# Optimization experiments

Measured on AMD Instinct MI355X. Metric: run time of the kernel, lower is better.

## Reference

```python
import jax, jax.numpy as jnp
from jax import lax


D_MODEL = 1024
BATCH = 16
SEQ = 2048
DEPTH = 4

N_EVEN = (DEPTH + 1) // 2
N_ODD = DEPTH // 2
HEAD_DIM = 64
EPS = 1e-6

A_WIDTH = D_MODEL // 2
A_EXPAND = 128
A_HEADS = A_WIDTH // A_EXPAND
A_HEAD_V = A_WIDTH // A_HEADS
A_CHUNK = 32

B_WIDTH = D_MODEL - A_WIDTH
B_HEADS = B_WIDTH // HEAD_DIM
DILATED_PATTERNS = ((128, 1), (512, 4), (2048, 16))
B_QBLOCK = 128
EVEN_IN = 4 * A_WIDTH + 3 * B_WIDTH

C_HEADS = D_MODEL // HEAD_DIM
C_KV_HEADS = 4
C_GROUP = C_HEADS // C_KV_HEADS
C_KV_WIDTH = C_KV_HEADS * HEAD_DIM
CMP_LEN = 32
CMP_STRIDE = 16
CMP_HIDDEN = 2 * HEAD_DIM
SLC_BLOCK = 64
SLC_TOPN = 8
SLC_QBLOCK = 32
WIN = 512
WIN_QBLOCK = 128
ODD_IN = D_MODEL + 6 * C_KV_WIDTH + 3 * C_HEADS

D_FF = -(-8 * D_MODEL // (3 * 256)) * 256


def rms_norm(x, g):
    xf = x.astype(jnp.float32)
    y = xf * lax.rsqrt(jnp.mean(xf * xf, axis=-1, keepdims=True) + EPS)
    return (y * g.astype(jnp.float32)).astype(x.dtype)


def alibi_slopes(n):
    return 2.0 ** (-8.0 * jnp.arange(1, n + 1, dtype=jnp.float32) / n)


def hgrn2(q, f_logit, v, gate, lb, o_gain):
    Bn, S, _ = q.shape
    f32 = jnp.float32
    f = lb + (1.0 - lb) * jax.nn.sigmoid(f_logit.astype(f32))
    log_f = jnp.log(f)
    k = 1.0 - f
    q = jax.nn.silu(q.astype(f32))
    v = v.astype(f32)
    n_chunk = S // A_CHUNK

    def chunks(t, d):
        return t.reshape(Bn, n_chunk, A_CHUNK, A_HEADS, d).transpose(1, 0, 3, 2, 4)

    qc, kc, lc = chunks(q, A_EXPAND), chunks(k, A_EXPAND), chunks(log_f, A_EXPAND)
    vc = chunks(v, A_HEAD_V)
    causal = jnp.tril(jnp.ones((A_CHUNK, A_CHUNK), dtype=bool))[:, :, None]

    def step(state, inp):
        qb, kb, vb, lf = inp
        b = jnp.cumsum(lf, axis=-2)
        b_last = b[..., -1:, :]
        diff = b[..., :, None, :] - b[..., None, :, :]
        decay = jnp.exp(jnp.where(causal, diff, -jnp.inf))
        scores = jnp.einsum('bhtk,bhsk,bhtsk->bhts', qb, kb, decay)
        out = (jnp.einsum('bhts,bhsv->bhtv', scores, vb)
               + jnp.einsum('bhtk,bhkv->bhtv', qb * jnp.exp(b), state))
        new_state = (jnp.exp(b_last)[..., 0, :, None] * state
                     + jnp.einsum('bhsk,bhsv->bhkv', kb * jnp.exp(b_last - b), vb))
        return new_state, out

    state0 = jnp.zeros((Bn, A_HEADS, A_EXPAND, A_HEAD_V), f32)
    _, o = lax.scan(step, state0, (qc, kc, vc, lc))
    o = o.transpose(1, 0, 3, 2, 4).reshape(Bn, S, A_HEADS, A_HEAD_V)
    o = o * lax.rsqrt(jnp.mean(o * o, axis=-1, keepdims=True) + EPS)
    return o.reshape(Bn, S, A_WIDTH) * o_gain.astype(f32) * jax.nn.silu(gate.astype(f32))


def dilated_branch(q, k, v, window, dilation, slopes):
    Bn, H, S, dh = q.shape
    L = S // dilation
    w = window // dilation
    qb = min(B_QBLOCK, L)
    nb = L // qb

    def sub(t):
        return t.reshape(Bn, H, L, dilation, dh).transpose(0, 1, 3, 2, 4)

    pad = ((0, 0), (0, 0), (0, 0), (w, 0), (0, 0))
    kp = jnp.pad(sub(k), pad)
    vp = jnp.pad(sub(v), pad)
    kidx = jnp.arange(nb)[:, None] * qb + jnp.arange(qb + w)[None, :]
    k_band = kp[:, :, :, kidx]
    v_band = vp[:, :, :, kidx]
    q_blk = sub(q).reshape(Bn, H, dilation, nb, qb, dh)
    j = jnp.arange(qb)[:, None] - jnp.arange(qb + w)[None, :] + w
    valid = (j >= 0) & (j <= w) & (kidx[:, None, :] >= w)
    s = (jnp.einsum('bhrnqd,bhrnkd->bhrnqk', q_blk, k_band) * dh ** -0.5
         - slopes[:, None, None, None, None] * (j * dilation).astype(jnp.float32))
    s = jnp.where(valid, s, -jnp.inf)
    m = jnp.max(s, axis=-1, keepdims=True)
    e = jnp.exp(s - m)
    l = jnp.sum(e, axis=-1, keepdims=True)
    o = jnp.einsum('bhrnqk,bhrnkd->bhrnqd', e, v_band) / l
    lse = (m + jnp.log(l))[..., 0]
    o = o.reshape(Bn, H, dilation, L, dh).transpose(0, 1, 3, 2, 4).reshape(Bn, H, S, dh)
    lse = lse.reshape(Bn, H, dilation, L).transpose(0, 1, 3, 2).reshape(Bn, H, S)
    return o, lse


def hybrid_mixer(h, w_in, lb, o_gain, q_gain, k_gain, w_out):
    Bn, S, _ = h.shape
    dt = h.dtype
    proj = h @ w_in
    split_at = [A_WIDTH * i for i in range(1, 5)] + [4 * A_WIDTH + B_WIDTH * i for i in range(1, 3)]
    a_q, a_f, a_i, a_g, b_q, b_k, b_v = jnp.split(proj, split_at, axis=-1)
    a_out = hgrn2(a_q, a_f, a_i, a_g, lb, o_gain)

    def heads(t):
        return t.reshape(Bn, S, B_HEADS, HEAD_DIM).transpose(0, 2, 1, 3).astype(jnp.float32)

    q = rms_norm(heads(b_q), q_gain)
    k = rms_norm(heads(b_k), k_gain)
    v = heads(b_v)
    slopes = alibi_slopes(B_HEADS)
    outs, lses = zip(*[dilated_branch(q, k, v, win, dil, slopes) for (win, dil) in DILATED_PATTERNS])
    wts = jax.nn.softmax(jnp.stack(lses), axis=0)
    b_out = jnp.einsum('nbhs,nbhsd->bshd', wts, jnp.stack(outs)).reshape(Bn, S, B_WIDTH)
    mixed = jnp.concatenate([a_out, b_out], axis=-1).astype(dt)
    return mixed @ w_out


def nsa_mixer(h, w_in, q_gain, k_gain, cmp_pe, cmp_w1, cmp_w2, w_out):
    Bn, S, _ = h.shape
    dt = h.dtype
    f32 = jnp.float32
    scale = HEAD_DIM ** -0.5
    proj = h @ w_in
    q, kc, vc, ks, vs, kw, vw, g = jnp.split(
        proj, [D_MODEL + C_KV_WIDTH * i for i in range(7)], axis=-1)
    q = rms_norm(q.reshape(Bn, S, C_KV_HEADS, C_GROUP, HEAD_DIM)
                 .transpose(0, 2, 3, 1, 4).astype(f32), q_gain)

    def kv_heads(t):
        return t.reshape(Bn, S, C_KV_HEADS, HEAD_DIM).transpose(0, 2, 1, 3).astype(f32)

    kc, vc, ks, vs, kw, vw = (kv_heads(t) for t in (kc, vc, ks, vs, kw, vw))
    ks = rms_norm(ks, k_gain[1])
    kw = rms_norm(kw, k_gain[2])
    gates = jax.nn.sigmoid(g.astype(f32)).reshape(Bn, S, 3, C_KV_HEADS, C_GROUP).transpose(2, 0, 3, 4, 1)[..., None]
    slopes = alibi_slopes(C_HEADS).reshape(C_KV_HEADS, C_GROUP)
    pos = jnp.arange(S)

    n_cmp = (S - CMP_LEN) // CMP_STRIDE + 1
    cidx = jnp.arange(n_cmp)[:, None] * CMP_STRIDE + jnp.arange(CMP_LEN)[None, :]

    def compress(t, pe, w1, w2):
        blocks = t[:, :, cidx] + pe.astype(f32)
        blocks = blocks.reshape(Bn, C_KV_HEADS, n_cmp, CMP_LEN * HEAD_DIM)
        return jax.nn.silu(blocks @ w1.astype(f32)) @ w2.astype(f32)

    k_cmp = rms_norm(compress(kc, cmp_pe[0], cmp_w1[0], cmp_w2[0]), k_gain[0])
    v_cmp = compress(vc, cmp_pe[1], cmp_w1[1], cmp_w2[1])
    dist_c = (pos[:, None] - cidx[:, -1][None, :]).astype(f32)
    s_c = (jnp.einsum('bgjtd,bgnd->bgjtn', q, k_cmp) * scale
           - slopes[None, :, :, None, None] * dist_c)
    s_c = jnp.where(dist_c >= 0, s_c, -jnp.inf)
    m_c = jnp.max(s_c, axis=-1, keepdims=True)
    e_c = jnp.exp(s_c - jnp.where(jnp.isfinite(m_c), m_c, 0.0))
    l_c = jnp.sum(e_c, axis=-1, keepdims=True)
    p_c = e_c / jnp.where(l_c > 0, l_c, 1.0)
    o_cmp = jnp.einsum('bgjtn,bgnd->bgjtd', p_c, v_cmp)

    n_slc = S // SLC_BLOCK
    blk = jnp.arange(n_slc)
    c_start = cidx[:, 0]
    overlap = ((c_start[:, None] < (blk[None, :] + 1) * SLC_BLOCK)
               & (c_start[:, None] + CMP_LEN > blk[None, :] * SLC_BLOCK)).astype(f32)
    importance = jnp.einsum('bgjtn,nm->bgtm', p_c, overlap)
    cur = (pos // SLC_BLOCK)[:, None]
    forced = (blk[None, :] == 0) | (blk[None, :] == cur) | (blk[None, :] == cur - 1)
    score = jnp.where(blk[None, :] > cur, -jnp.inf, jnp.where(forced, jnp.inf, importance))
    n_top = min(SLC_TOPN, n_slc)
    top_s, top_i = lax.top_k(score, n_top)
    top_ok = top_s > -jnp.inf
    k_blocks = ks.reshape(Bn, C_KV_HEADS, n_slc, SLC_BLOCK, HEAD_DIM)
    v_blocks = vs.reshape(Bn, C_KV_HEADS, n_slc, SLC_BLOCK, HEAD_DIM)
    gather = jax.vmap(jax.vmap(lambda tb, idx: tb[idx]))
    n_sel_keys = n_top * SLC_BLOCK

    def sel_block(args):
        qb, ib, okb, tb = args
        kg = gather(k_blocks, ib).reshape(Bn, C_KV_HEADS, SLC_QBLOCK, n_sel_keys, HEAD_DIM)
        vg = gather(v_blocks, ib).reshape(Bn, C_KV_HEADS, SLC_QBLOCK, n_sel_keys, HEAD_DIM)
        kpos = (ib[..., None] * SLC_BLOCK + jnp.arange(SLC_BLOCK)).reshape(Bn, C_KV_HEADS, SLC_QBLOCK, n_sel_keys)
        ok = jnp.broadcast_to(okb[..., None], ib.shape + (SLC_BLOCK,)).reshape(Bn, C_KV_HEADS, SLC_QBLOCK, n_sel_keys)
        dist = tb[:, None] - kpos
        valid = (dist >= 0) & ok
        s = (jnp.einsum('bgjqd,bgqmd->bgjqm', qb, kg) * scale
             - slopes[None, :, :, None, None] * dist[:, :, None].astype(f32))
        s = jnp.where(valid[:, :, None], s, -jnp.inf)
        return jnp.einsum('bgjqm,bgqmd->bgjqd', jax.nn.softmax(s, axis=-1), vg)

    n_qb = S // SLC_QBLOCK
    q_r = q.reshape(Bn, C_KV_HEADS, C_GROUP, n_qb, SLC_QBLOCK, HEAD_DIM).transpose(3, 0, 1, 2, 4, 5)
    i_r = top_i.reshape(Bn, C_KV_HEADS, n_qb, SLC_QBLOCK, n_top).transpose(2, 0, 1, 3, 4)
    ok_r = top_ok.reshape(Bn, C_KV_HEADS, n_qb, SLC_QBLOCK, n_top).transpose(2, 0, 1, 3, 4)
    t_r = pos.reshape(n_qb, SLC_QBLOCK)
    o_slc = lax.map(sel_block, (q_r, i_r, ok_r, t_r)).transpose(1, 2, 3, 0, 4, 5).reshape(
        Bn, C_KV_HEADS, C_GROUP, S, HEAD_DIM)

    pad = ((0, 0), (0, 0), (WIN, 0), (0, 0))
    kw_p = jnp.pad(kw, pad)
    vw_p = jnp.pad(vw, pad)
    band = jnp.arange(WIN_QBLOCK + WIN)

    def win_block(args):
        qb, start = args
        kb = lax.dynamic_slice_in_dim(kw_p, start, WIN_QBLOCK + WIN, axis=2)
        vb = lax.dynamic_slice_in_dim(vw_p, start, WIN_QBLOCK + WIN, axis=2)
        qpos = start + jnp.arange(WIN_QBLOCK)
        kpos = start - WIN + band
        dist = qpos[:, None] - kpos[None, :]
        valid = (dist >= 0) & (dist < WIN) & (kpos[None, :] >= 0)
        s = (jnp.einsum('bgjqd,bgkd->bgjqk', qb, kb) * scale
             - slopes[None, :, :, None, None] * dist.astype(f32))
        s = jnp.where(valid, s, -jnp.inf)
        return jnp.einsum('bgjqk,bgkd->bgjqd', jax.nn.softmax(s, axis=-1), vb)

    n_wb = S // WIN_QBLOCK
    q_w = q.reshape(Bn, C_KV_HEADS, C_GROUP, n_wb, WIN_QBLOCK, HEAD_DIM).transpose(3, 0, 1, 2, 4, 5)
    starts = jnp.arange(n_wb) * WIN_QBLOCK
    o_win = lax.map(win_block, (q_w, starts)).transpose(1, 2, 3, 0, 4, 5).reshape(
        Bn, C_KV_HEADS, C_GROUP, S, HEAD_DIM)

# ... rest of the reference not shown
```

## Files before the change

kernel.hip:

```cpp
#include <hip/hip_runtime.h>
#include <hip/hip_cooperative_groups.h>
#include <cstdio>
#include <cstdint>
#include <cstring>
namespace cg = cooperative_groups;

typedef unsigned short u16;
using bf16x8 = __attribute__((ext_vector_type(8))) short;
using f32x16 = __attribute__((ext_vector_type(16))) float;
using u32x4v = __attribute__((ext_vector_type(4))) unsigned;
#define DI __device__ __forceinline__
#define MFMA32(a, b, c) __builtin_amdgcn_mfma_f32_32x32x16_bf16((a), (b), (c), 0, 0, 0)

#ifndef MK_MULTI
#define MK_MULTI 0
#endif

constexpr int T_ = 32768, S_ = 2048;
constexpr float EPSF = 1e-6f;
constexpr float LOG2E = 1.4426950408889634f, LN2 = 0.6931471805599453f;
constexpr int LD_EVEN = 3584, LD_ODD = 2816, DFF = 2816;
constexpr int NT = 512;
#define LAS __attribute__((address_space(3)))
using f32x4v = __attribute__((ext_vector_type(4))) float;
// ... 201 lines not shown
    unsigned _o0 = vo0, _o1 = vo1; asm volatile("" : "+v"(_o0), "+v"(_o1)); \
    __builtin_amdgcn_global_load_lds((const unsigned*)(_g + _o0), (LAS unsigned*)((P) + tid * 16), 16, 0, 0); \
    __builtin_amdgcn_global_load_lds((const unsigned*)(_g + _o1), (LAS unsigned*)((P) + tid * 16 + 8192), 16, 0, 0); } while (0)
#define LDA(dst, b, h) _Pragma("unroll") for (int m = 0; m < 4; ++m) _Pragma("unroll") for (int k = 0; k < 2; ++k) \
    dst[m][k] = *(const bf16x8*)(SA_(b, h) + lds_byte(wr * 64 + m * 16 + fr, k * 32 + fq * 8))
#define LDB(dst, b, h) _Pragma("unroll") for (int n = 0; n < 2; ++n) _Pragma("unroll") for (int k = 0; k < 2; ++k) \
    dst[n][k] = *(const bf16x8*)(SB_(b, h) + lds_byte(wc * 32 + n * 16 + fr, k * 32 + fq * 8))
#define MMA(ai, bj, At_, Bx_) do { __builtin_amdgcn_s_setprio(1); \
    _Pragma("unroll") for (int m = 0; m < 4; ++m) _Pragma("unroll") for (int n = 0; n < 2; ++n) _Pragma("unroll") for (int k = 0; k < 2; ++k) \
      acc[ai][bj][m][n] = __builtin_amdgcn_mfma_f32_16x16x32_bf16(Bx_[n][k], At_[m][k], acc[ai][bj][m][n], 0, 0, 0); \
    __builtin_amdgcn_s_setprio(0); } while (0)
#define WAIT_V(n) asm volatile("s_waitcnt vmcnt(" #n ")" ::: "memory")
#define WAIT_L(n) asm volatile("s_waitcnt lgkmcnt(" #n ")" ::: "memory")
#define BAR __builtin_amdgcn_s_barrier()
#define SCHED __builtin_amdgcn_sched_barrier(0)
  for (int it = 0;; ++it) {
    const long L = (long)it * gridDim.x + blockIdx.x;
    if (L >= nwg) break;
    int wgid = (int)L;
    { const int q = nwg / 8, r = nwg % 8, xcd = wgid % 8, off = wgid / 8; wgid = (xcd < r ? xcd * (q + 1) : r * (q + 1) + (xcd - r) * q) + off; }
    const int nig = 8 * nN, gid = wgid / nig, fm = gid * 8, gsz = (nM - fm) < 8 ? (nM - fm) : 8;
    const int pm = fm + ((wgid % nig) % gsz), pn = (wgid % nig) / gsz;
    const int brow = pm * 256, bcol = pn * 256;
    f32x4v acc[2][2][4][2];
#pragma unroll
    for (int a = 0; a < 2; ++a)
#pragma unroll
      for (int b = 0; b < 2; ++b)
#pragma unroll
        for (int m = 0; m < 4; ++m)
#pragma unroll
          for (int n = 0; n < 2; ++n) acc[a][b][m][n] = (f32x4v){0.f, 0.f, 0.f, 0.f};
    bf16x8 At[4][2], B0[2][2], B1[2][2];
    __syncthreads();
    STAGE(SB_(0, 0), Bt, bcol, 0); STAGE(SA_(0, 0), A, brow, 0);
    STAGE(SB_(0, 1), Bt, bcol + 128, 0); STAGE(SA_(0, 1), A, brow + 128, 0);
    if (wr == 1) BAR;
    WAIT_V(4); BAR;
    STAGE(SB_(1, 0), Bt, bcol, 1); STAGE(SA_(1, 0), A, brow, 1); STAGE(SB_(1, 1), Bt, bcol + 128, 1);
    WAIT_V(6); BAR;
    for (int t = 0; t < nt - 2; t += 2) {
      LDB(B0, 0, 0); SCHED; LDA(At, 0, 0); STAGE(SA_(1, 1), A, brow + 128, t + 1);
      WAIT_L(8); BAR; WAIT_L(0); MMA(0, 0, At, B0); BAR; SCHED;
      LDB(B1, 0, 1); STAGE(SB_(0, 0), Bt, bcol, t + 2);
      BAR; WAIT_L(0); MMA(0, 1, At, B1); BAR;
      LDA(At, 0, 1); STAGE(SA_(0, 0), A, brow, t + 2);
      BAR; WAIT_L(0); MMA(1, 0, At, B0); BAR; SCHED;
      STAGE(SB_(0, 1), Bt, bcol + 128, t + 2);
      WAIT_V(6); BAR; MMA(1, 1, At, B1); BAR;
      LDB(B0, 1, 0); SCHED; LDA(At, 1, 0); STAGE(SA_(0, 1), A, brow + 128, t + 2);
      WAIT_L(8); BAR; WAIT_L(0); MMA(0, 0, At, B0); BAR; SCHED;
      LDB(B1, 1, 1); STAGE(SB_(1, 0), Bt, bcol, t + 3);
      BAR; WAIT_L(0); MMA(0, 1, At, B1); BAR;
      LDA(At, 1, 1); STAGE(SA_(1, 0), A, brow, t + 3);
      BAR; WAIT_L(0); MMA(1, 0, At, B0); BAR; SCHED;
      STAGE(SB_(1, 1), Bt, bcol + 128, t + 3);
      WAIT_V(6); BAR; MMA(1, 1, At, B1); BAR;
    }
    { LDB(B0, 0, 0); LDA(At, 0, 0); STAGE(SA_(1, 1), A, brow + 128, nt - 1);
      BAR; WAIT_L(0); MMA(0, 0, At, B0); BAR;
      LDB(B1, 0, 1); BAR; WAIT_L(0); MMA(0, 1, At, B1); BAR;
      LDA(At, 0, 1); WAIT_V(4); BAR; WAIT_L(0); MMA(1, 0, At, B0); MMA(1, 1, At, B1); BAR; }
    { LDB(B0, 1, 0); LDA(At, 1, 0); WAIT_V(2); BAR; WAIT_L(0); MMA(0, 0, At, B0); BAR;
      LDB(B1, 1, 1); WAIT_V(0); BAR; WAIT_L(0); MMA(0, 1, At, B1); BAR;
      LDA(At, 1, 1); BAR; WAIT_L(0); MMA(1, 0, At, B0); MMA(1, 1, At, B1); BAR; }
    if (wr == 0) BAR;
    int tid2 = tid; asm volatile("" : "+v"(tid2));
    const int fr2 = tid2 & 15, fq2 = (tid2 >> 4) & 3, wc2 = (tid2 >> 6) & 3, wr2 = tid2 >> 8;
#pragma unroll
    for (int ai = 0; ai < 2; ++ai)
#pragma unroll
      for (int m = 0; m < 4; ++m) {
        const size_t row = (size_t)(brow + ai * 128 + wr2 * 64 + m * 16 + fr2);
#pragma unroll
        for (int bj = 0; bj < 2; ++bj) {
          const int cb = bcol + bj * 128 + wc2 * 32 + fq2 * 4;
          if (EPI == 0) {
#pragma unroll
            for (int n = 0; n < 2; ++n) {
              uint2 o; o.x = pack2(acc[ai][bj][m][n][0], acc[ai][bj][m][n][1]); o.y = pack2(acc[ai][bj][m][n][2], acc[ai][bj][m][n][3]);
              *(uint2*)(outb + row * ldc + cb + n * 16) = o;
            }
          } else if (EPI == 1) {
#pragma unroll
            for (int n = 0; n < 2; ++n) {
              const size_t idx = row * 1024 + cb + n * 16;
              const f32x4v r4 = *(const f32x4v*)(res + idx);
              *(f32x4v*)(outf + idx) = r4 + acc[ai][bj][m][n];
            }
          } else {
            const f32x4v gv = acc[ai][bj][m][0], uv = acc[ai][bj][m][1];
            uint2 o; o.x = pack2(fsilu(gv[0]) * uv[0], fsilu(gv[1]) * uv[1]); o.y = pack2(fsilu(gv[2]) * uv[2], fsilu(gv[3]) * uv[3]);
            *(uint2*)(outb + row * DFF + ((bcol + bj * 128 + wc2 * 32) >> 1) + fq2 * 4) = o;
          }
        }
      }
  }
  __syncthreads();
#undef SA_
#undef SB_
#undef STAGE
#undef LDA
#undef LDB
#undef MMA
}

#define MFMA16(a, b, c) __builtin_amdgcn_mfma_f32_16x16x32_bf16((a), (b), (c), 0, 0, 0)
DI void hgrn_item(const Params& p, int li, int item, char* smem) {
  u16* Qt = (u16*)smem;
  u16* Kt = Qt + 16 * 136;
  u16* Kh = Kt + 16 * 136;
  u16* Vt = Kh + 128 * 24;
  float* Pc = (float*)(Vt + 32 * 24);
// ... 101 lines not shown
    uint4 raw = *(const uint4*)(qrow + kk * 16 + hh * 8);
    unpack8(raw, f[kk]);
#pragma unroll
    for (int j = 0; j < 8; ++j) ss += f[kk][j] * f[kk][j];
  }
  ss += __shfl_xor(ss, 32);
  const float rs = rsqrtf(ss * (1.f / 64.f) + EPSF) * (0.125f * LOG2E);
#pragma unroll
  for (int kk = 0; kk < 4; ++kk) {
#pragma unroll
    for (int j = 0; j < 8; ++j) f[kk][j] *= rs * gain[kk * 16 + hh * 8 + j];
    qf[kk] = as_bf16x8(pack8(f[kk]));
  }
}

template <int NTH> struct KVRegs { u32x4v k[512 / NTH]; u32x4v v[512 / NTH]; };
template <int NTH>
DI void kv_load(int tid, const u16* kb, const u16* vb, size_t stride, int r0, int rlo, int rhi, KVRegs<NTH>& rg) {
  const int dp = tid & 7;
#pragma unroll
  for (int j = 0; j < 512 / NTH; ++j) {
    const int r = r0 + (tid >> 3) + (NTH / 8) * j;
    u32x4v kv = {0u, 0u, 0u, 0u}, vv = {0u, 0u, 0u, 0u};
    if (r >= rlo && r < rhi) { kv = *(const u32x4v*)(kb + (size_t)r * stride + dp * 8); vv = *(const u32x4v*)(vb + (size_t)r * stride + dp * 8); }
    rg.k[j] = kv; rg.v[j] = vv;
  }
}
template <int NTH>
DI void kv_store(int tid, const KVRegs<NTH>& rg, const float* __restrict__ kgain, u16* Ks, u16* Vts) {
  const int dp = tid & 7;
#pragma unroll
  for (int j = 0; j < 512 / NTH; ++j) {
    const int key = (tid >> 3) + (NTH / 8) * j;
    uint4 kv = make_uint4(rg.k[j][0], rg.k[j][1], rg.k[j][2], rg.k[j][3]);
    const u32x4v vv = rg.v[j];
    if (kgain) {
      float f[8]; unpack8(kv, f);
      float ss = 0.f;
#pragma unroll
      for (int e = 0; e < 8; ++e) ss += f[e] * f[e];
      ss += __shfl_xor(ss, 1); ss += __shfl_xor(ss, 2); ss += __shfl_xor(ss, 4);
      const float rs = rsqrtf(ss * (1.f / 64.f) + EPSF);
#pragma unroll
      for (int e = 0; e < 8; ++e) f[e] *= rs * kgain[dp * 8 + e];
      kv = pack8(f);
    }
    *(uint4*)(Ks + key * 72 + dp * 8) = kv;
    u16* vd = Vts + (dp * 8) * 72 + key;
    vd[0 * 72] = (u16)(vv[0] & 0xffffu); vd[1 * 72] = (u16)(vv[0] >> 16);
    vd[2 * 72] = (u16)(vv[1] & 0xffffu); vd[3 * 72] = (u16)(vv[1] >> 16);
    vd[4 * 72] = (u16)(vv[2] & 0xffffu); vd[5 * 72] = (u16)(vv[2] >> 16);
    vd[6 * 72] = (u16)(vv[3] & 0xffffu); vd[7 * 72] = (u16)(vv[3] >> 16);
  }
}

DI void score_stage(const bf16x8 (&qf)[4], const u16* Ks, int lane, float sk, float sb, int lower, int lim, f32x16 (&s)[2], float& mx) {
  const int lr = lane & 31, hh = lane >> 5;
#pragma unroll
  for (int sub = 0; sub < 2; ++sub) {
#pragma unroll
    for (int i = 0; i < 16; ++i) s[sub][i] = fmaf(sk, (float)(sub * 32 + (i & 3) + 8 * (i >> 2)), sb);
#pragma unroll
    for (int kk = 0; kk < 4; ++kk) {
      bf16x8 kf = *(const bf16x8*)(Ks + (sub * 32 + lr) * 72 + kk * 16 + hh * 8);
      s[sub] = MFMA32(kf, qf[kk], s[sub]);
    }
  }
// ... 17 lines not shown
  mx = fmaxf(mx, __shfl_xor(mx, 32));
}

DI void pv_stage(const f32x16 (&s)[2], const u16* Vts, f32x16 (&o)[2], int lane) {
  const int lr = lane & 31, hh = lane >> 5;
#pragma unroll
  for (int sub = 0; sub < 2; ++sub)
#pragma unroll
    for (int st = 0; st < 2; ++st) {
      uint4 pk;
      pk.x = pack2(s[sub][8 * st + 0], s[sub][8 * st + 1]); pk.y = pack2(s[sub][8 * st + 2], s[sub][8 * st + 3]);
      pk.z = pack2(s[sub][8 * st + 4], s[sub][8 * st + 5]); pk.w = pack2(s[sub][8 * st + 6], s[sub][8 * st + 7]);
      const bf16x8 pf = as_bf16x8(pk);
#pragma unroll
      for (int dt = 0; dt < 2; ++dt) {
        const u16* vp = Vts + (dt * 32 + lr) * 72 + sub * 32 + 16 * st + 4 * hh;
        const uint2 lo = *(const uint2*)vp, hi = *(const uint2*)(vp + 8);
        const bf16x8 vf = as_bf16x8(make_uint4(lo.x, lo.y, hi.x, hi.y));
        o[dt] = MFMA32(vf, pf, o[dt]);
      }
    }
}

DI void flash_stage(const bf16x8 (&qf)[4], const u16* Ks, const u16* Vts, f32x16 (&o)[2], float& m, float& l, int lane,
                    float sk, float sb, int lower, int lim) {
  f32x16 s[2]; float mx;
  score_stage(qf, Ks, lane, sk, sb, lower, lim, s, mx);
  const float mn = fmaxf(m, mx);
  const float alpha = fexp2(m - mn);
  const bool same = (mn == m);
  m = mn;
// ... 4 lines not shown
    for (int i = 0; i < 16; ++i) { const float pv = fexp2(s[sub][i] - mn); s[sub][i] = pv; ls += pv; }
  l = l * alpha + ls;
  if (!__all(same)) {
#pragma unroll
    for (int dt = 0; dt < 2; ++dt)
#pragma unroll
      for (int i = 0; i < 16; ++i) o[dt][i] *= alpha;
  }
  pv_stage(s, Vts, o, lane);
}

DI void dilated_item(const Params& p, int li, int pairitem, char* smem) {
  const int tfull = tidx();
  const int half = tfull >> 8, tid = tfull & 255;
  const int item = pairitem * 2 + half;
  u16* Ks = (u16*)(smem + half * 18432); u16* Vts = Ks + 64 * 72;
  const int lane = tid & 63, w = tid >> 6, lr = lane & 31, hh = lane >> 5;
  const int idx16 = item & 15; const int br = (item >> 4) % 3; const int hb = (item / 48) & 7; const int b = item / 384;
  const int d = br == 0 ? 1 : (br == 1 ? 4 : 16);
  const int tiles = 16 / d;
  const int resid = idx16 / tiles, tile = idx16 % tiles;
  const int u0 = tile * 128;
  const int uq = u0 + 32 * w + lr; const int tq = uq * d + resid;
  const u16* prow = p.proj + (size_t)(b * S_ + tq) * LD_EVEN;
  bf16x8 qf[4];
  load_q(prow + 2048 + hb * 64, p.hy_qg + li * 64, hh, qf);
  const float slope2 = fexp2(-(float)(hb + 1)) * LOG2E;
  const float sk = slope2 * (float)d;
  const u16* kb = p.proj + (size_t)(b * S_ + resid) * LD_EVEN + 2560 + hb * 64;
  const u16* vb = kb + 512;
  const size_t stride = (size_t)d * LD_EVEN;
  const float* kg = p.hy_kg + li * 64;
  f32x16 o[2]; o[0] = zero16(); o[1] = zero16();
  float m = -1e30f, l = 0.f;
  const int uw = u0 + 32 * w;
  KVRegs<256> rg;
  kv_load<256>(tid, kb, vb, stride, u0 - 128, 0, 1 << 30, rg);
#pragma unroll 1
  for (int st = 0; st < 4; ++st) {
    const int ub = u0 - 128 + 64 * st;
    __syncthreads();
    kv_store<256>(tid, rg, kg, Ks, Vts);
    __syncthreads();
    if (st + 1 < 4) kv_load<256>(tid, kb, vb, stride, ub + 64, 0, 1 << 30, rg);
    if (ub + 63 >= 0 && ub <= uw + 31 && ub + 63 >= uw - 128) {
      const int lim = uq - ub;
      const int lower = max(lim - 128, -ub);
      const float sb = slope2 * (float)(ub * d + resid) + sk * (float)(4 * hh);
      flash_stage(qf, Ks, Vts, o, m, l, lane, sk, sb, lower, lim);
    }
  }
  const float lt = l + __shfl_xor(l, 32);
  const float inv = 1.f / lt;
  const size_t trow = (size_t)br * T_ + (size_t)b * S_ + tq;
  if (hh == 0) p.lse[trow * 8 + hb] = (m + log2f(lt)) * LN2;
  u16* orow = p.obr + trow * 512 + hb * 64;
#pragma unroll
  for (int dt = 0; dt < 2; ++dt)
#pragma unroll
    for (int q4 = 0; q4 < 4; ++q4) {
      uint2 ov; ov.x = pack2(o[dt][4 * q4] * inv, o[dt][4 * q4 + 1] * inv); ov.y = pack2(o[dt][4 * q4 + 2] * inv, o[dt][4 * q4 + 3] * inv);
      *(uint2*)(orow + dt * 32 + 8 * q4 + 4 * hh) = ov;
    }
  __syncthreads();
}

DI void post_even_phase(const Params& p, int li) {
  const int tid = tidx();
  const int rsel = tid >> 7, c8 = tid & 127;
  for (int it = blockIdx.x; it < T_ / 4; it += gridDim.x) {
    const int t = it * 4 + rsel;
    const int c = c8 * 8;
    float val[8];
    if (c8 < 64) {
      uint4 raw = *(const uint4*)(p.hbuf + (size_t)t * 1024 + c);
      float o[8]; unpack8(raw, o);
      float ss = 0.f;
#pragma unroll
      for (int j = 0; j < 8; ++j) ss += o[j] * o[j];
// ... 76 lines not shown
#pragma unroll
      for (int j = 0; j < 8; ++j) v[j] *= rs * p.nsa_kg[(li * 3 + 0) * 64 + c8 * 8 + j];
    }
    const int nn = nt * 32 + r;
    if (nn >= 127) {
#pragma unroll
      for (int j = 0; j < 8; ++j) v[j] = 0.f;
    }
    u16* dst = (kv == 0 ? p.kcmp : p.vcmp) + ((size_t)(b * 4 + g) * 128 + nn) * 64 + c8 * 8;
    *(uint4*)dst = pack8(v);
  }
  __syncthreads();
}

DI void nsa_item(const Params& p, int li, int item, char* smem) {
  u16* Ks = (u16*)smem; u16* Vts = Ks + 64 * 72;
  float* impA = (float*)(smem + 18432);
  float* impB = impA + 8192;
  float* imp = impB + 8192;
  unsigned* selm = (unsigned*)(imp + 64 * 33);
  const int tid = tidx(), lane = tid & 63, wv = tid >> 6, lr = lane & 31, hh = lane >> 5;
  const int w = wv & 3, half = wv >> 2;
  const int tt = item & 31, g = (item >> 5) & 3, b = item >> 7;
  const int t0 = tt * 64; const int cur = t0 >> 6;
  const int hd = g * 4 + w;
  const int tokl = 32 * half + lr;
  const int tq = t0 + tokl;
  const u16* pb = p.proj + (size_t)b * S_ * LD_ODD;
  const u16* prow = pb + (size_t)tq * LD_ODD;
  bf16x8 qf[4];
  load_q(prow + g * 256 + w * 64, p.nsa_qg + li * 64, hh, qf);
  const float slope2 = fexp2(-0.5f * (float)(hd + 1)) * LOG2E;
  const float g0 = fsigmoid(bf2f(prow[2560 + 0 + g * 4 + w]));
  const float g1 = fsigmoid(bf2f(prow[2560 + 16 + g * 4 + w]));
  const float g2 = fsigmoid(bf2f(prow[2560 + 32 + g * 4 + w]));
  f32x16 ot[2]; ot[0] = zero16(); ot[1] = zero16();
  {
    const u16* kb = p.kcmp + (size_t)(b * 4 + g) * 128 * 64;
    const u16* vb = p.vcmp + (size_t)(b * 4 + g) * 128 * 64;
    const float sk = 16.f * slope2;
    const int limc = (tq - 31) >> 4;
    float m = -1e30f, l = 0.f;
    KVRegs<512> rg;
#pragma unroll
    for (int st = 0; st < 2; ++st) {
      if (1024 * st > t0) continue;
      kv_load<512>(tid, kb, vb, 64, 64 * st, 0, 128, rg);
      __syncthreads();
      kv_store<512>(tid, rg, nullptr, Ks, Vts);
      __syncthreads();
      f32x16 s[2]; float mx;
      const float sb = slope2 * (float)(1024 * st + 31) + sk * (float)(4 * hh);
      score_stage(qf, Ks, lane, sk, sb, 0, min(limc, 126) - 64 * st, s, mx);
      const float mn = fmaxf(m, mx);
      float ls = 0.f;
#pragma unroll
      for (int sub = 0; sub < 2; ++sub)
#pragma unroll
        for (int i = 0; i < 16; ++i) ls += fexp2(s[sub][i] - mn);
      l = l * fexp2(m - mn) + ls;
      m = mn;
    }
    const float lt = l + __shfl_xor(l, 32);
    const float inv = lt > 0.f ? 1.f / lt : 0.f;
    f32x16 o[2]; o[0] = zero16(); o[1] = zero16();
#pragma unroll
    for (int st = 0; st < 2; ++st) {
      if (1024 * st > t0) {
#pragma unroll
        for (int G = 0; G < 16; ++G) {
          if ((G & 1) == hh) { impA[(w * 64 + tokl) * 32 + 16 * st + G] = 0.f; impB[(w * 64 + tokl) * 32 + 16 * st + G] = 0.f; }
        }
        continue;
      }
      kv_load<512>(tid, kb, vb, 64, 64 * st, 0, 128, rg);
      __syncthreads();
      kv_store<512>(tid, rg, nullptr, Ks, Vts);
      __syncthreads();
      f32x16 s[2]; float mx;
      const float sb = slope2 * (float)(1024 * st + 31) + sk * (float)(4 * hh);
      score_stage(qf, Ks, lane, sk, sb, 0, min(limc, 126) - 64 * st, s, mx);
#pragma unroll
      for (int sub = 0; sub < 2; ++sub)
#pragma unroll
        for (int i = 0; i < 16; ++i) s[sub][i] = fexp2(s[sub][i] - m) * inv;
#pragma unroll
      for (int sub = 0; sub < 2; ++sub)
#pragma unroll
        for (int q4 = 0; q4 < 4; ++q4) {
          const int G = 16 * st + 8 * sub + 2 * q4 + hh;
          impA[(w * 64 + tokl) * 32 + G] = (s[sub][4 * q4] + s[sub][4 * q4 + 1]) + (s[sub][4 * q4 + 2] + s[sub][4 * q4 + 3]);
          impB[(w * 64 + tokl) * 32 + G] = s[sub][4 * q4 + 3];
        }
      pv_stage(s, Vts, o, lane);
    }
#pragma unroll
    for (int dt = 0; dt < 2; ++dt)
#pragma unroll
      for (int i = 0; i < 16; ++i) ot[dt][i] += g0 * o[dt][i];
  }
  __syncthreads();
  for (int idx = tid; idx < 2048; idx += NT) {
    const int tok = idx >> 5, mm = idx & 31;
    float a = 0.f;
#pragma unroll
    for (int ww = 0; ww < 4; ++ww) a += impA[(ww * 64 + tok) * 32 + mm] + (mm > 0 ? impB[(ww * 64 + tok) * 32 + mm - 1] : 0.f);
    imp[tok * 33 + mm] = a;
  }
  __syncthreads();
  if (tid < 64) {
    unsigned sel = 1u | (1u << cur) | (cur > 0 ? (1u << (cur - 1)) : 0u);
    int cnt = __popc(sel);
    const float* im = imp + tid * 33;
    for (int r = cnt; r < 8; ++r) {
      int best = -1; float bv = 0.f;
      for (int mm = 0; mm <= cur; ++mm) {
        if ((sel >> mm) & 1u) continue;
        const float v = im[mm];
        if (best < 0 || v > bv) { best = mm; bv = v; }
      }
      if (best < 0) break;
      sel |= 1u << best;
    }
    selm[tid] = sel;
  }
  __syncthreads();
  const unsigned myMask = selm[tokl];
  unsigned uni = 0u;
#pragma unroll 8
  for (int i = 0; i < 64; ++i) uni |= selm[i];
  {
    f32x16 o[2]; o[0] = zero16(); o[1] = zero16();
    float m = -1e30f, l = 0.f;
    const u16* kb = pb + 1536 + g * 64; const u16* vb = pb + 1792 + g * 64;
    const float* kg = p.nsa_kg + (li * 3 + 1) * 64;
    KVRegs<512> rg;
    unsigned rem = uni;
    int mb = __builtin_ctz(rem);
    kv_load<512>(tid, kb, vb, LD_ODD, 64 * mb, 0, S_, rg);
#pragma unroll 1
    while (true) {
      rem &= rem - 1u;
      __syncthreads();
      kv_store<512>(tid, rg, kg, Ks, Vts);
      __syncthreads();
      const int mbn = rem ? __builtin_ctz(rem) : -1;
      if (mbn >= 0) kv_load<512>(tid, kb, vb, LD_ODD, 64 * mbn, 0, S_, rg);
      const bool selb = (myMask >> mb) & 1u;
      const float sb = slope2 * (float)(64 * mb) + slope2 * (float)(4 * hh);
      flash_stage(qf, Ks, Vts, o, m, l, lane, slope2, sb, 0, selb ? (tq - 64 * mb) : -1);
      if (mbn < 0) break;
      mb = mbn;
    }
    const float lt = l + __shfl_xor(l, 32);
    const float sc = g1 / lt;
#pragma unroll
    for (int dt = 0; dt < 2; ++dt)
#pragma unroll
      for (int i = 0; i < 16; ++i) ot[dt][i] += sc * o[dt][i];
  }
  {
    f32x16 o[2]; o[0] = zero16(); o[1] = zero16();
    float m = -1e30f, l = 0.f;
    const u16* kb = pb + 2048 + g * 64; const u16* vb = pb + 2304 + g * 64;
    const float* kg = p.nsa_kg + (li * 3 + 2) * 64;
    const int mlo = (t0 - 511) < 0 ? 0 : ((t0 - 511) >> 6);
    KVRegs<512> rg;
    kv_load<512>(tid, kb, vb, LD_ODD, 64 * mlo, 0, S_, rg);
#pragma unroll 1
    for (int mb = mlo; mb <= cur; ++mb) {
      __syncthreads();
      kv_store<512>(tid, rg, kg, Ks, Vts);
      __syncthreads();
      if (mb + 1 <= cur) kv_load<512>(tid, kb, vb, LD_ODD, 64 * (mb + 1), 0, S_, rg);
      const int lim = tq - 64 * mb;
      const float sb = slope2 * (float)(64 * mb) + slope2 * (float)(4 * hh);
      flash_stage(qf, Ks, Vts, o, m, l, lane, slope2, sb, lim - 511, lim);
    }
    const float lt = l + __shfl_xor(l, 32);
    const float sc = g2 / lt;
#pragma unroll
    for (int dt = 0; dt < 2; ++dt)
#pragma unroll
      for (int i = 0; i < 16; ++i) ot[dt][i] += sc * o[dt][i];
  }
  u16* orow = p.hbuf + (size_t)(b * S_ + tq) * 1024 + g * 256 + w * 64;
#pragma unroll
  for (int dt = 0; dt < 2; ++dt)
#pragma unroll
    for (int q4 = 0; q4 < 4; ++q4) {
      uint2 ov; ov.x = pack2(ot[dt][4 * q4], ot[dt][4 * q4 + 1]); ov.y = pack2(ot[dt][4 * q4 + 2], ot[dt][4 * q4 + 3]);
      *(uint2*)(orow + dt * 32 + 8 * q4 + 4 * hh) = ov;
    }
  __syncthreads();
}

DI void run_phase(const Params& p, int ph, char* smem) {
  if (ph == 0) { prep_phase(p, smem); return; }
  const int l = (ph - 1) >> 3, s = (ph - 1) & 7, li = l >> 1;
  const bool even = (l & 1) == 0;
  const float* xin = (l == 0) ? p.x : p.out;
  switch (s) {
    case 0: rmsnorm_phase(xin, p.attn_norm + l * 1024, p.hbuf); break;
    case 1:
      if (even) gemm_phase<0>(p.hbuf, p.wt_hy_in + (size_t)li * 3584 * 1024, 1024, 14, p.proj, LD_EVEN, nullptr, nullptr, smem);
      else gemm_phase<0>(p.hbuf, p.wt_nsa_in + (size_t)li * 2816 * 1024, 1024, 11, p.proj, LD_ODD, nullptr, nullptr, smem);
      break;
    case 2:
// ... 104 lines not shown
```

Before: 7.044 ms.

## Double-buffer KV tiles, prefetch next GEMM tile, parallelize NSA top-k selection

```diff
diff --git a/kernel.hip b/kernel.hip
--- a/kernel.hip
+++ b/kernel.hip
@@ -239,14 +239,21 @@
 #define WAIT_L(n) asm volatile("s_waitcnt lgkmcnt(" #n ")" ::: "memory")
 #define BAR __builtin_amdgcn_s_barrier()
 #define SCHED __builtin_amdgcn_sched_barrier(0)
-  for (int it = 0;; ++it) {
-    const long L = (long)it * gridDim.x + blockIdx.x;
-    if (L >= nwg) break;
-    int wgid = (int)L;
+  auto tile_of = [&](long Lq, int& brow_, int& bcol_, int& pn_) {
+    int wgid = (int)Lq;
     { const int q = nwg / 8, r = nwg % 8, xcd = wgid % 8, off = wgid / 8; wgid = (xcd < r ? xcd * (q + 1) : r * (q + 1) + (xcd - r) * q) + off; }
     const int nig = 8 * nN, gid = wgid / nig, fm = gid * 8, gsz = (nM - fm) < 8 ? (nM - fm) : 8;
-    const int pm = fm + ((wgid % nig) % gsz), pn = (wgid % nig) / gsz;
-    const int brow = pm * 256, bcol = pn * 256;
+    const int pm = fm + ((wgid % nig) % gsz);
+    pn_ = (wgid % nig) / gsz; brow_ = pm * 256; bcol_ = pn_ * 256;
+  };
+#define STAGE7(br_, bc_) do { STAGE(SB_(0, 0), Bt, bc_, 0); STAGE(SA_(0, 0), A, br_, 0); STAGE(SB_(0, 1), Bt, (bc_) + 128, 0); STAGE(SA_(0, 1), A, (br_) + 128, 0); \
+    STAGE(SB_(1, 0), Bt, bc_, 1); STAGE(SA_(1, 0), A, br_, 1); STAGE(SB_(1, 1), Bt, (bc_) + 128, 1); } while (0)
+  long L = blockIdx.x;
+  bool have = L < nwg;
+  int brow = 0, bcol = 0, pn = 0;
+  __syncthreads();
+  if (have) { tile_of(L, brow, bcol, pn); STAGE7(brow, bcol); }
+  while (have) {
     f32x4v acc[2][2][4][2];
 #pragma unroll
     for (int a = 0; a < 2; ++a)
@@ -257,13 +264,9 @@
 #pragma unroll
           for (int n = 0; n < 2; ++n) acc[a][b][m][n] = (f32x4v){0.f, 0.f, 0.f, 0.f};
     bf16x8 At[4][2], B0[2][2], B1[2][2];
-    __syncthreads();
-    STAGE(SB_(0, 0), Bt, bcol, 0); STAGE(SA_(0, 0), A, brow, 0);
-    STAGE(SB_(0, 1), Bt, bcol + 128, 0); STAGE(SA_(0, 1), A, brow + 128, 0);
     if (wr == 1) BAR;
-    WAIT_V(4); BAR;
-    STAGE(SB_(1, 0), Bt, bcol, 1); STAGE(SA_(1, 0), A, brow, 1); STAGE(SB_(1, 1), Bt, bcol + 128, 1);
-    WAIT_V(6); BAR;
+    WAIT_V(0); BAR;
+    BAR;
     for (int t = 0; t < nt - 2; t += 2) {
       LDB(B0, 0, 0); SCHED; LDA(At, 0, 0); STAGE(SA_(1, 1), A, brow + 128, t + 1);
       WAIT_L(8); BAR; WAIT_L(0); MMA(0, 0, At, B0); BAR; SCHED;
@@ -290,6 +293,10 @@
       LDB(B1, 1, 1); WAIT_V(0); BAR; WAIT_L(0); MMA(0, 1, At, B1); BAR;
       LDA(At, 1, 1); BAR; WAIT_L(0); MMA(1, 0, At, B0); MMA(1, 1, At, B1); BAR; }
     if (wr == 0) BAR;
+    const long Ln = L + gridDim.x;
+    const bool haven = Ln < nwg;
+    int browN = 0, bcolN = 0, pnN = 0;
+    if (haven) { tile_of(Ln, browN, bcolN, pnN); STAGE7(browN, bcolN); }
     int tid2 = tid; asm volatile("" : "+v"(tid2));
     const int fr2 = tid2 & 15, fq2 = (tid2 >> 4) & 3, wc2 = (tid2 >> 6) & 3, wr2 = tid2 >> 8;
 #pragma unroll
@@ -320,8 +327,10 @@
           }
         }
       }
-  }
-  __syncthreads();
+    L = Ln; have = haven; brow = browN; bcol = bcolN; pn = pnN;
+  }
+  __syncthreads();
+#undef STAGE7
 #undef SA_
 #undef SB_
 #undef STAGE
@@ -453,43 +462,58 @@
   }
 }
 
-template <int NTH> struct KVRegs { u32x4v k[512 / NTH]; u32x4v v[512 / NTH]; };
+constexpr int VS = 68;
+constexpr int KVBUF = 18432;
+template <int NTH> struct KVRegs { u32x4v r[NTH == 256 ? 4 : 2]; };
+DI void kv_ld2(const u16* src, size_t stride, int ra, int rb, int rlo, int rhi, int dp, u32x4v& x0, u32x4v& x1) {
+  const u32x4v z = {0u, 0u, 0u, 0u};
+  x0 = z; x1 = z;
+  if (ra >= rlo && ra < rhi) x0 = *(const u32x4v*)(src + (size_t)ra * stride + dp * 8);
+  if (rb >= rlo && rb < rhi) x1 = *(const u32x4v*)(src + (size_t)rb * stride + dp * 8);
+}
 template <int NTH>
 DI void kv_load(int tid, const u16* kb, const u16* vb, size_t stride, int r0, int rlo, int rhi, KVRegs<NTH>& rg) {
-  const int dp = tid & 7;
-#pragma unroll
-  for (int j = 0; j < 512 / NTH; ++j) {
-    const int r = r0 + (tid >> 3) + (NTH / 8) * j;
-    u32x4v kv = {0u, 0u, 0u, 0u}, vv = {0u, 0u, 0u, 0u};
-    if (r >= rlo && r < rhi) { kv = *(const u32x4v*)(kb + (size_t)r * stride + dp * 8); vv = *(const u32x4v*)(vb + (size_t)r * stride + dp * 8); }
-    rg.k[j] = kv; rg.v[j] = vv;
+  const int dp = tid & 7, kq = (tid & 255) >> 3;
+  if (NTH == 256) {
+    kv_ld2(kb, stride, r0 + kq, r0 + kq + 32, rlo, rhi, dp, rg.r[0], rg.r[1]);
+    kv_ld2(vb, stride, r0 + 2 * kq, r0 + 2 * kq + 1, rlo, rhi, dp, rg.r[2], rg.r[3]);
+  } else {
+    if (tid < 256) kv_ld2(kb, stride, r0 + kq, r0 + kq + 32, rlo, rhi, dp, rg.r[0], rg.r[1]);
+    else kv_ld2(vb, stride, r0 + 2 * kq, r0 + 2 * kq + 1, rlo, rhi, dp, rg.r[0], rg.r[1]);
+  }
+}
+DI void k_store1(u32x4v x, int key, int dp, const float* __restrict__ kgain, u16* Ks) {
+  uint4 kv = make_uint4(x[0], x[1], x[2], x[3]);
+  if (kgain) {
+    float f[8]; unpack8(kv, f);
+    float ss = 0.f;
+#pragma unroll
+    for (int e = 0; e < 8; ++e) ss += f[e] * f[e];
+    ss += __shfl_xor(ss, 1); ss += __shfl_xor(ss, 2); ss += __shfl_xor(ss, 4);
+    const float rs = rsqrtf(ss * (1.f / 64.f) + EPSF);
+#pragma unroll
+    for (int e = 0; e < 8; ++e) f[e] *= rs * kgain[dp * 8 + e];
+    kv = pack8(f);
+  }
+  *(uint4*)(Ks + key * 72 + dp * 8) = kv;
+}
+DI void v_store2(u32x4v v0, u32x4v v1, int kp, int dp, u16* Vts) {
+  unsigned* vd = (unsigned*)(Vts + (dp * 8) * VS + 2 * kp);
+#pragma unroll
+  for (int d = 0; d < 4; ++d) {
+    vd[(2 * d) * (VS / 2)] = (v0[d] & 0xffffu) | (v1[d] << 16);
+    vd[(2 * d + 1) * (VS / 2)] = (v0[d] >> 16) | (v1[d] & 0xffff0000u);
   }
 }
 template <int NTH>
 DI void kv_store(int tid, const KVRegs<NTH>& rg, const float* __restrict__ kgain, u16* Ks, u16* Vts) {
-  const int dp = tid & 7;
-#pragma unroll
-  for (int j = 0; j < 512 / NTH; ++j) {
-    const int key = (tid >> 3) + (NTH / 8) * j;
-    uint4 kv = make_uint4(rg.k[j][0], rg.k[j][1], rg.k[j][2], rg.k[j][3]);
-    const u32x4v vv = rg.v[j];
-    if (kgain) {
-      float f[8]; unpack8(kv, f);
-      float ss = 0.f;
-#pragma unroll
-      for (int e = 0; e < 8; ++e) ss += f[e] * f[e];
-      ss += __shfl_xor(ss, 1); ss += __shfl_xor(ss, 2); ss += __shfl_xor(ss, 4);
-      const float rs = rsqrtf(ss * (1.f / 64.f) + EPSF);
-#pragma unroll
-      for (int e = 0; e < 8; ++e) f[e] *= rs * kgain[dp * 8 + e];
-      kv = pack8(f);
-    }
-    *(uint4*)(Ks + key * 72 + dp * 8) = kv;
-    u16* vd = Vts + (dp * 8) * 72 + key;
-    vd[0 * 72] = (u16)(vv[0] & 0xffffu); vd[1 * 72] = (u16)(vv[0] >> 16);
-    vd[2 * 72] = (u16)(vv[1] & 0xffffu); vd[3 * 72] = (u16)(vv[1] >> 16);
-    vd[4 * 72] = (u16)(vv[2] & 0xffffu); vd[5 * 72] = (u16)(vv[2] >> 16);
-    vd[6 * 72] = (u16)(vv[3] & 0xffffu); vd[7 * 72] = (u16)(vv[3] >> 16);
+  const int dp = tid & 7, kq = (tid & 255) >> 3;
+  if (NTH == 256) {
+    k_store1(rg.r[0], kq, dp, kgain, Ks); k_store1(rg.r[1], kq + 32, dp, kgain, Ks);
+    v_store2(rg.r[2], rg.r[3], kq, dp, Vts);
+  } else {
+    if (tid < 256) { k_store1(rg.r[0], kq, dp, kgain, Ks); k_store1(rg.r[1], kq + 32, dp, kgain, Ks); }
+    else v_store2(rg.r[0], rg.r[1], kq, dp, Vts);
   }
 }
 
@@ -537,7 +561,7 @@
       const bf16x8 pf = as_bf16x8(pk);
 #pragma unroll
       for (int dt = 0; dt < 2; ++dt) {
-        const u16* vp = Vts + (dt * 32 + lr) * 72 + sub * 32 + 16 * st + 4 * hh;
+        const u16* vp = Vts + (dt * 32 + lr) * VS + sub * 32 + 16 * st + 4 * hh;
         const uint2 lo = *(const uint2*)vp, hi = *(const uint2*)(vp + 8);
         const bf16x8 vf = as_bf16x8(make_uint4(lo.x, lo.y, hi.x, hi.y));
         o[dt] = MFMA32(vf, pf, o[dt]);
@@ -572,12 +596,12 @@
   const int tfull = tidx();
   const int half = tfull >> 8, tid = tfull & 255;
   const int item = pairitem * 2 + half;
-  u16* Ks = (u16*)(smem + half * 18432); u16* Vts = Ks + 64 * 72;
+  char* kvb = smem + half * (2 * KVBUF);
   const int lane = tid & 63, w = tid >> 6, lr = lane & 31, hh = lane >> 5;
   const int idx16 = item & 15; const int br = (item >> 4) % 3; const int hb = (item / 48) & 7; const int b = item / 384;
   const int d = br == 0 ? 1 : (br == 1 ? 4 : 16);
-  const int tiles = 16 / d;
-  const int resid = idx16 / tiles, tile = idx16 % tiles;
+  const int tile = idx16 / d, resid = idx16 % d;
+  const int st0 = (d >= 2 && tile == 0) ? 2 : 0;
   const int u0 = tile * 128;
   const int uq = u0 + 32 * w + lr; const int tq = uq * d + resid;
   const u16* prow = p.proj + (size_t)(b * S_ + tq) * LD_EVEN;
@@ -593,20 +617,24 @@
   float m = -1e30f, l = 0.f;
   const int uw = u0 + 32 * w;
   KVRegs<256> rg;
-  kv_load<256>(tid, kb, vb, stride, u0 - 128, 0, 1 << 30, rg);
+  kv_load<256>(tid, kb, vb, stride, u0 - 128 + 64 * st0, 0, 1 << 30, rg);
+  __syncthreads();
+  kv_store<256>(tid, rg, kg, (u16*)(kvb + (st0 & 1) * KVBUF), (u16*)(kvb + (st0 & 1) * KVBUF) + 64 * 72);
+  kv_load<256>(tid, kb, vb, stride, u0 - 64 + 64 * st0, 0, 1 << 30, rg);
+  __syncthreads();
 #pragma unroll 1
-  for (int st = 0; st < 4; ++st) {
+  for (int st = st0; st < 4; ++st) {
     const int ub = u0 - 128 + 64 * st;
-    __syncthreads();
-    kv_store<256>(tid, rg, kg, Ks, Vts);
-    __syncthreads();
-    if (st + 1 < 4) kv_load<256>(tid, kb, vb, stride, ub + 64, 0, 1 << 30, rg);
+    u16* Ks = (u16*)(kvb + (st & 1) * KVBUF); u16* Vts = Ks + 64 * 72;
+    if (st + 1 < 4) { u16* Kn = (u16*)(kvb + ((st + 1) & 1) * KVBUF); kv_store<256>(tid, rg, kg, Kn, Kn + 64 * 72); }
+    if (st + 2 < 4) kv_load<256>(tid, kb, vb, stride, ub + 128, 0, 1 << 30, rg);
     if (ub + 63 >= 0 && ub <= uw + 31 && ub + 63 >= uw - 128) {
       const int lim = uq - ub;
       const int lower = max(lim - 128, -ub);
       const float sb = slope2 * (float)(ub * d + resid) + sk * (float)(4 * hh);
       flash_stage(qf, Ks, Vts, o, m, l, lane, sk, sb, lower, lim);
     }
+    __syncthreads();
   }
   const float lt = l + __shfl_xor(l, 32);
   const float inv = 1.f / lt;
@@ -620,7 +648,6 @@
       uint2 ov; ov.x = pack2(o[dt][4 * q4] * inv, o[dt][4 * q4 + 1] * inv); ov.y = pack2(o[dt][4 * q4 + 2] * inv, o[dt][4 * q4 + 3] * inv);
       *(uint2*)(orow + dt * 32 + 8 * q4 + 4 * hh) = ov;
     }
-  __syncthreads();
 }
 
 DI void post_even_phase(const Params& p, int li) {
@@ -727,8 +754,7 @@
 }
 
 DI void nsa_item(const Params& p, int li, int item, char* smem) {
-  u16* Ks = (u16*)smem; u16* Vts = Ks + 64 * 72;
-  float* impA = (float*)(smem + 18432);
+  float* impA = (float*)(smem + 2 * KVBUF);
   float* impB = impA + 8192;
   float* imp = impB + 8192;
   unsigned* selm = (unsigned*)(imp + 64 * 33);
@@ -752,19 +778,27 @@
     const u16* kb = p.kcmp + (size_t)(b * 4 + g) * 128 * 64;
     const u16* vb = p.vcmp + (size_t)(b * 4 + g) * 128 * 64;
     const float sk = 16.f * slope2;
-    const int limc = (tq - 31) >> 4;
+    const int limc = min((tq - 31) >> 4, 126);
+    const int nst = (1024 > t0) ? 1 : 2;
+    {
+      KVRegs<512> rg0;
+      kv_load<512>(tid, kb, vb, 64, 0, 0, 128, rg0);
+      __syncthreads();
+      kv_store<512>(tid, rg0, nullptr, (u16*)smem, (u16*)smem + 64 * 72);
+      if (nst > 1) {
+        kv_load<512>(tid, kb, vb, 64, 64, 0, 128, rg0);
+        kv_store<512>(tid, rg0, nullptr, (u16*)(smem + KVBUF), (u16*)(smem + KVBUF) + 64 * 72);
+      }
+    }
+    __syncthreads();
     float m = -1e30f, l = 0.f;
-    KVRegs<512> rg;
 #pragma unroll
     for (int st = 0; st < 2; ++st) {
-      if (1024 * st > t0) continue;
-      kv_load<512>(tid, kb, vb, 64, 64 * st, 0, 128, rg);
-      __syncthreads();
-      kv_store<512>(tid, rg, nullptr, Ks, Vts);
-      __syncthreads();
+      if (st >= nst) continue;
+      const u16* Ks = (const u16*)(smem + st * KVBUF);
       f32x16 s[2]; float mx;
       const float sb = slope2 * (float)(1024 * st + 31) + sk * (float)(4 * hh);
-      score_stage(qf, Ks, lane, sk, sb, 0, min(limc, 126) - 64 * st, s, mx);
+      score_stage(qf, Ks, lane, sk, sb, 0, limc - 64 * st, s, mx);
       const float mn = fmaxf(m, mx);
       float ls = 0.f;
 #pragma unroll
@@ -779,20 +813,17 @@
     f32x16 o[2]; o[0] = zero16(); o[1] = zero16();
 #pragma unroll
     for (int st = 0; st < 2; ++st) {
-      if (1024 * st > t0) {
+      if (st >= nst) {
 #pragma unroll
         for (int G = 0; G < 16; ++G) {
           if ((G & 1) == hh) { impA[(w * 64 + tokl) * 32 + 16 * st + G] = 0.f; impB[(w * 64 + tokl) * 32 + 16 * st + G] = 0.f; }
         }
         continue;
       }
-      kv_load<512>(tid, kb, vb, 64, 64 * st, 0, 128, rg);
-      __syncthreads();
-      kv_store<512>(tid, rg, nullptr, Ks, Vts);
-      __syncthreads();
+      const u16* Ks = (const u16*)(smem + st * KVBUF); const u16* Vts = Ks + 64 * 72;
       f32x16 s[2]; float mx;
       const float sb = slope2 * (float)(1024 * st + 31) + sk * (float)(4 * hh);
-      score_stage(qf, Ks, lane, sk, sb, 0, min(limc, 126) - 64 * st, s, mx);
+      score_stage(qf, Ks, lane, sk, sb, 0, limc - 64 * st, s, mx);
 #pragma unroll
       for (int sub = 0; sub < 2; ++sub)
 #pragma unroll
@@ -812,6 +843,9 @@
 #pragma unroll
       for (int i = 0; i < 16; ++i) ot[dt][i] += g0 * o[dt][i];
   }
+  const u16* kbs = pb + 1536 + g * 64; const u16* vbs = pb + 1792 + g * 64;
+  KVRegs<512> rg;
+  kv_load<512>(tid, kbs, vbs, LD_ODD, 0, 0, S_, rg);
   __syncthreads();
   for (int idx = tid; idx < 2048; idx += NT) {
     const int tok = idx >> 5, mm = idx & 31;
@@ -821,21 +855,34 @@
     imp[tok * 33 + mm] = a;
   }
   __syncthreads();
-  if (tid < 64) {
+  float* ots = impA + tid;
+#pragma unroll
+  for (int dt = 0; dt < 2; ++dt)
+#pragma unroll
+    for (int i = 0; i < 16; ++i) ots[(dt * 16 + i) * NT] = ot[dt][i];
+  {
+    const int tok = tid >> 3, sub8 = tid & 7;
     unsigned sel = 1u | (1u << cur) | (cur > 0 ? (1u << (cur - 1)) : 0u);
-    int cnt = __popc(sel);
-    const float* im = imp + tid * 33;
+    const int cnt = __popc(sel);
+    float cv[4];
+#pragma unroll
+    for (int e = 0; e < 4; ++e) cv[e] = imp[tok * 33 + sub8 * 4 + e];
     for (int r = cnt; r < 8; ++r) {
-      int best = -1; float bv = 0.f;
-      for (int mm = 0; mm <= cur; ++mm) {
-        if ((sel >> mm) & 1u) continue;
-        const float v = im[mm];
-        if (best < 0 || v > bv) { best = mm; bv = v; }
-      }
-      if (best < 0) break;
-      sel |= 1u << best;
-    }
-    selm[tid] = sel;
+      float bv = -1.f; int bi = 64;
+#pragma unroll
+      for (int e = 0; e < 4; ++e) {
+        const int mm = sub8 * 4 + e;
+        const bool ok = (mm <= cur) && !((sel >> mm) & 1u);
+        if (ok && cv[e] > bv) { bv = cv[e]; bi = mm; }
+      }
+#pragma unroll
+      for (int off = 1; off < 8; off <<= 1) {
+        const float ov = __shfl_xor(bv, off); const int oi = __shfl_xor(bi, off);
+        if (ov > bv || (ov == bv && oi < bi)) { bv = ov; bi = oi; }
+      }
+      if (bi < 64) sel |= 1u << bi;
+    }
+    if (sub8 == 0) selm[tok] = sel;
   }
   __syncthreads();
   const unsigned myMask = selm[tokl];
@@ -845,32 +892,38 @@
   {
     f32x16 o[2]; o[0] = zero16(); o[1] = zero16();
     float m = -1e30f, l = 0.f;
-    const u16* kb = pb + 1536 + g * 64; const u16* vb = pb + 1792 + g * 64;
     const float* kg = p.nsa_kg + (li * 3 + 1) * 64;
-    KVRegs<512> rg;
-    unsigned rem = uni;
-    int mb = __builtin_ctz(rem);
-    kv_load<512>(tid, kb, vb, LD_ODD, 64 * mb, 0, S_, rg);
+    unsigned rem = uni & (uni - 1u);
+    int mb = 0;
+    int mbn = rem ? __builtin_ctz(rem) : -1;
+    kv_store<512>(tid, rg, kg, (u16*)smem, (u16*)smem + 64 * 72);
+    if (mbn >= 0) kv_load<512>(tid, kbs, vbs, LD_ODD, 64 * mbn, 0, S_, rg);
+    __syncthreads();
+    int par = 0;
 #pragma unroll 1
     while (true) {
-      rem &= rem - 1u;
-      __syncthreads();
-      kv_store<512>(tid, rg, kg, Ks, Vts);
-      __syncthreads();
-      const int mbn = rem ? __builtin_ctz(rem) : -1;
-      if (mbn >= 0) kv_load<512>(tid, kb, vb, LD_ODD, 64 * mbn, 0, S_, rg);
+      u16* Ks = (u16*)(smem + par * KVBUF); u16* Vts = Ks + 64 * 72;
+      int mbn2 = -1;
+      if (mbn >= 0) {
+        u16* Kn = (u16*)(smem + (par ^ 1) * KVBUF);
+        kv_store<512>(tid, rg, kg, Kn, Kn + 64 * 72);
+        rem &= rem - 1u;
+        mbn2 = rem ? __builtin_ctz(rem) : -1;
+        if (mbn2 >= 0) kv_load<512>(tid, kbs, vbs, LD_ODD, 64 * mbn2, 0, S_, rg);
+      }
       const bool selb = (myMask >> mb) & 1u;
       const float sb = slope2 * (float)(64 * mb) + slope2 * (float)(4 * hh);
-      flash_stage(qf, Ks, Vts, o, m, l, lane, slope2, sb, 0, selb ? (tq - 64 * mb) : -1);
+      if (__any(selb)) flash_stage(qf, Ks, Vts, o, m, l, lane, slope2, sb, 0, selb ? (tq - 64 * mb) : -1);
+      __syncthreads();
       if (mbn < 0) break;
-      mb = mbn;
+      mb = mbn; mbn = mbn2; par ^= 1;
     }
     const float lt = l + __shfl_xor(l, 32);
     const float sc = g1 / lt;
 #pragma unroll
     for (int dt = 0; dt < 2; ++dt)
 #pragma unroll
-      for (int i = 0; i < 16; ++i) ot[dt][i] += sc * o[dt][i];
+      for (int i = 0; i < 16; ++i) ots[(dt * 16 + i) * NT] += sc * o[dt][i];
   }
   {
     f32x16 o[2]; o[0] = zero16(); o[1] = zero16();
@@ -878,33 +931,34 @@
     const u16* kb = pb + 2048 + g * 64; const u16* vb = pb + 2304 + g * 64;
     const float* kg = p.nsa_kg + (li * 3 + 2) * 64;
     const int mlo = (t0 - 511) < 0 ? 0 : ((t0 - 511) >> 6);
-    KVRegs<512> rg;
     kv_load<512>(tid, kb, vb, LD_ODD, 64 * mlo, 0, S_, rg);
+    kv_store<512>(tid, rg, kg, (u16*)smem, (u16*)smem + 64 * 72);
+    if (mlo + 1 <= cur) kv_load<512>(tid, kb, vb, LD_ODD, 64 * (mlo + 1), 0, S_, rg);
+    __syncthreads();
 #pragma unroll 1
     for (int mb = mlo; mb <= cur; ++mb) {
-      __syncthreads();
-      kv_store<512>(tid, rg, kg, Ks, Vts);
-      __syncthreads();
-      if (mb + 1 <= cur) kv_load<512>(tid, kb, vb, LD_ODD, 64 * (mb + 1), 0, S_, rg);
+      const int par = (mb - mlo) & 1;
+      u16* Ks = (u16*)(smem + par * KVBUF); u16* Vts = Ks + 64 * 72;
+      if (mb + 1 <= cur) { u16* Kn = (u16*)(smem + (par ^ 1) * KVBUF); kv_store<512>(tid, rg, kg, Kn, Kn + 64 * 72); }
+      if (mb + 2 <= cur) kv_load<512>(tid, kb, vb, LD_ODD, 64 * (mb + 2), 0, S_, rg);
       const int lim = tq - 64 * mb;
       const float sb = slope2 * (float)(64 * mb) + slope2 * (float)(4 * hh);
       flash_stage(qf, Ks, Vts, o, m, l, lane, slope2, sb, lim - 511, lim);
+      __syncthreads();
     }
     const float lt = l + __shfl_xor(l, 32);
     const float sc = g2 / lt;
+    u16* orow = p.hbuf + (size_t)(b * S_ + tq) * 1024 + g * 256 + w * 64;
 #pragma unroll
     for (int dt = 0; dt < 2; ++dt)
 #pragma unroll
-      for (int i = 0; i < 16; ++i) ot[dt][i] += sc * o[dt][i];
-  }
-  u16* orow = p.hbuf + (size_t)(b * S_ + tq) * 1024 + g * 256 + w * 64;
-#pragma unroll
-  for (int dt = 0; dt < 2; ++dt)
-#pragma unroll
-    for (int q4 = 0; q4 < 4; ++q4) {
-      uint2 ov; ov.x = pack2(ot[dt][4 * q4], ot[dt][4 * q4 + 1]); ov.y = pack2(ot[dt][4 * q4 + 2], ot[dt][4 * q4 + 3]);
-      *(uint2*)(orow + dt * 32 + 8 * q4 + 4 * hh) = ov;
-    }
+      for (int q4 = 0; q4 < 4; ++q4) {
+        const float a0 = ots[(dt * 16 + 4 * q4 + 0) * NT] + sc * o[dt][4 * q4 + 0], a1 = ots[(dt * 16 + 4 * q4 + 1) * NT] + sc * o[dt][4 * q4 + 1];
+        const float a2 = ots[(dt * 16 + 4 * q4 + 2) * NT] + sc * o[dt][4 * q4 + 2], a3 = ots[(dt * 16 + 4 * q4 + 3) * NT] + sc * o[dt][4 * q4 + 3];
+        uint2 ov; ov.x = pack2(a0, a1); ov.y = pack2(a2, a3);
+        *(uint2*)(orow + dt * 32 + 8 * q4 + 4 * hh) = ov;
+      }
+  }
   __syncthreads();
 }
 
```

Result: faster. 6.864 ms (-2.5%).
